# Performance work log

Measured on AMD Instinct MI355X. Metric: run time of the kernel, lower is better.

## Reference

```python
"""Hybrid decoder block: one layer of a parallel-branch (Griffin-style gated merge) trunk.

Layer l (pre-RMSNorm everywhere, plain residual adds):
  h  = x + 0.5 * SwiGLU_1(RMSNorm(x))                      # macaron half-step FFN (before mixing)
  u  = RMSNorm(h);  P = u @ W_in                           # ONE combined input projection
       P columns -> [pool | q | k_cmp v_cmp | k_slc v_slc | k_win v_win | nsa gates | merge gates]
  a  = causal multi-scale pooling mixer (windows 2/4/8/16 per channel group)
  b  = native sparse attention (compressed / gathered top-k blocks / sliding window), NoPE
  m  = sigmoid(gp) * (a @ W_pool_up) + sigmoid(gn) * (b @ W_nsa_up)
  h  = h + m @ W_out                                      # ONE output projection
  h  = h + 0.5 * SwiGLU_2(RMSNorm(h))                      # macaron half-step FFN (after mixing)
out = RMSNorm_final(h)
Inputs: x (BATCH, SEQ, D_MODEL) float32 and per-layer weights stacked on a leading DEPTH axis.
Output: (BATCH, SEQ, D_MODEL).
"""
import jax, jax.numpy as jnp
from jax import lax
import numpy as np

D_MODEL = 2048
BATCH = 2
SEQ = 8192
DEPTH = 1

D_FF = 5632
POOL_WINDOWS = (2, 4, 8, 16)
POOL_GROUPS = 4
POOL_GROUP_DIM = 256
POOL_WIDTH = POOL_GROUPS * POOL_GROUP_DIM
N_HEADS = 16
N_KV_GROUPS = 4
HEADS_PER_GROUP = N_HEADS // N_KV_GROUPS
HEAD_DIM = 128
Q_WIDTH = N_HEADS * HEAD_DIM
KV_WIDTH = N_KV_GROUPS * HEAD_DIM
CMP_BLOCK = 32
CMP_STRIDE = 16
CMP_HIDDEN = 256
SEL_BLOCK = 64
SEL_TOPK = 16
WINDOW = 512
NSA_Q_BLOCK = 64
N_NSA_BRANCHES = 3
FORCE_BONUS = 1000.0
IN_WIDTH = POOL_WIDTH + Q_WIDTH + 6 * KV_WIDTH + N_NSA_BRANCHES * N_HEADS + 2 * D_MODEL
RMS_EPS = 1e-6


def rms_norm(x, g):
    xf = x.astype(jnp.float32)
    y = xf * lax.rsqrt(jnp.mean(xf * xf, axis=-1, keepdims=True) + RMS_EPS)
    return (y * g.astype(jnp.float32)).astype(x.dtype)


def swiglu(x, w_gate, w_up, w_down):
    return (jax.nn.silu(x @ w_gate) * (x @ w_up)) @ w_down


def masked_softmax(s, mask):
    s = jnp.where(mask, s.astype(jnp.float32), -jnp.inf)
    m = jnp.max(s, axis=-1, keepdims=True)
    m = jnp.where(jnp.isfinite(m), m, 0.0)
    p = jnp.exp(s - m)
    return p / jnp.maximum(jnp.sum(p, axis=-1, keepdims=True), 1e-30)


def pool_mixer(xp, pool_w, pool_scale):
    B, S, _ = xp.shape
    xf = xp.astype(jnp.float32)
    csum = jnp.concatenate([jnp.zeros((B, 1, POOL_WIDTH), jnp.float32), jnp.cumsum(xf, axis=1)], axis=1)
    t = jnp.arange(S)
    outs = []
    for gi, win in enumerate(POOL_WINDOWS):
        sl = slice(gi * POOL_GROUP_DIM, (gi + 1) * POOL_GROUP_DIM)
        cg = csum[..., sl]
        lo = jnp.maximum(t + 1 - win, 0)
        cnt = jnp.minimum(t + 1, win).astype(jnp.float32)
        outs.append((cg[:, 1:] - cg[:, lo]) / cnt[None, :, None] - xf[..., sl])
    pooled = jnp.stack(outs, axis=2).astype(xp.dtype)
    y = jnp.einsum('bsgc,gcd->bsgd', pooled, pool_w).reshape(B, S, POOL_WIDTH)
    return y * pool_scale


def compress_blocks(t, pe, w1, w2):
    B, S, G, Dh = t.shape
    n_sub = CMP_BLOCK // CMP_STRIDE
    n_chunk = S // CMP_STRIDE
    n_cmp = n_chunk - n_sub + 1
    c = t.reshape(B, n_chunk, CMP_STRIDE, G, Dh)
    blocks = jnp.concatenate([c[:, i:i + n_cmp] for i in range(n_sub)], axis=2)
    blocks = blocks + pe[None, None, :, None, :]
    flat = jnp.transpose(blocks, (0, 1, 3, 2, 4)).reshape(B, n_cmp, G, CMP_BLOCK * Dh)
    return jax.nn.silu(flat @ w1) @ w2


def nsa_mixer(q, kc, vc, ks, vs, kw, vw, gate_logits, pe_k, pe_v, k_w1, k_w2, v_w1, v_w2):
    B, S = q.shape[0], q.shape[1]
    G, HPG, DH = N_KV_GROUPS, HEADS_PER_GROUP, HEAD_DIM
    q = q.reshape(B, S, G, HPG, DH) * (DH ** -0.5)
    kc, vc, ks, vs, kw, vw = [a.reshape(B, S, G, DH) for a in (kc, vc, ks, vs, kw, vw)]
    gates = jax.nn.sigmoid(gate_logits.reshape(B, S, N_NSA_BRANCHES, G, HPG))

    k_cmp = compress_blocks(kc, pe_k, k_w1, k_w2)
    v_cmp = compress_blocks(vc, pe_v, v_w1, v_w2)
    n_cmp = k_cmp.shape[1]
    cmp_start = jnp.arange(n_cmp) * CMP_STRIDE
    cmp_end = cmp_start + CMP_BLOCK - 1

    n_blk = S // SEL_BLOCK
    n_sel = min(SEL_TOPK, n_blk)
    blk = jnp.arange(n_blk)
    sel_start = blk * SEL_BLOCK
    overlap = ((cmp_start[:, None] <= sel_start[None, :] + SEL_BLOCK - 1)
               & (cmp_end[:, None] >= sel_start[None, :])).astype(jnp.float32)
    ksb = jnp.transpose(ks.reshape(B, n_blk, SEL_BLOCK, G, DH), (0, 3, 1, 2, 4))
    vsb = jnp.transpose(vs.reshape(B, n_blk, SEL_BLOCK, G, DH), (0, 3, 1, 2, 4))
    b_idx = jnp.arange(B)[:, None, None, None]
    g_idx = jnp.arange(G)[None, None, :, None]

    kwp = jnp.pad(kw, ((0, 0), (WINDOW, 0), (0, 0), (0, 0)))
    vwp = jnp.pad(vw, ((0, 0), (WINDOW, 0), (0, 0), (0, 0)))

    def q_block(i):
        s0 = i * NSA_Q_BLOCK
        qb = lax.dynamic_slice_in_dim(q, s0, NSA_Q_BLOCK, axis=1)
        gb = lax.dynamic_slice_in_dim(gates, s0, NSA_Q_BLOCK, axis=1)
        t = s0 + jnp.arange(NSA_Q_BLOCK)

        s_c = jnp.einsum('bqghd,bngd->bqghn', qb, k_cmp)
        m_c = (cmp_end[None, :] <= t[:, None])[None, :, None, None, :]
        p_c = masked_softmax(s_c, m_c)
        o_c = jnp.einsum('bqghn,bngd->bqghd', p_c.astype(v_cmp.dtype), v_cmp)

        imp = jnp.einsum('bqghn,nm->bqgm', p_c, overlap)
        cur = t // SEL_BLOCK
        valid = sel_start[None, :] <= t[:, None]
        forced = (blk[None, :] == 0) | (blk[None, :] == cur[:, None]) | (blk[None, :] == cur[:, None] - 1)
        score = jnp.where(valid[None, :, None, :],
                          imp + jnp.where(forced, FORCE_BONUS, 0.0)[None, :, None, :], -FORCE_BONUS)
        top_v, top_i = lax.top_k(score, n_sel)
        sel_ok = top_v > -1.0
        k_g = ksb[b_idx, g_idx, top_i]
        v_g = vsb[b_idx, g_idx, top_i].reshape(B, NSA_Q_BLOCK, G, n_sel * SEL_BLOCK, DH)
        s_s = jnp.einsum('bqghd,bqgnld->bqghnl', qb, k_g).reshape(B, NSA_Q_BLOCK, G, HPG, n_sel * SEL_BLOCK)
        kpos = (top_i[..., None] * SEL_BLOCK + jnp.arange(SEL_BLOCK)).reshape(B, NSA_Q_BLOCK, G, n_sel * SEL_BLOCK)
        m_s = jnp.repeat(sel_ok, SEL_BLOCK, axis=-1) & (kpos <= t[None, :, None, None])
        p_s = masked_softmax(s_s, m_s[:, :, :, None, :])
        o_s = jnp.einsum('bqghk,bqgkd->bqghd', p_s.astype(v_g.dtype), v_g)

        k_w = lax.dynamic_slice_in_dim(kwp, s0, NSA_Q_BLOCK + WINDOW, axis=1)
        v_w = lax.dynamic_slice_in_dim(vwp, s0, NSA_Q_BLOCK + WINDOW, axis=1)
        kpos_w = s0 - WINDOW + jnp.arange(NSA_Q_BLOCK + WINDOW)
        m_w = ((kpos_w[None, :] <= t[:, None]) & (kpos_w[None, :] > t[:, None] - WINDOW)
               & (kpos_w[None, :] >= 0))[None, :, None, None, :]
        s_w = jnp.einsum('bqghd,bkgd->bqghk', qb, k_w)
        p_w = masked_softmax(s_w, m_w)
        o_w = jnp.einsum('bqghk,bkgd->bqghd', p_w.astype(v_w.dtype), v_w)

        return (gb[:, :, 0, :, :, None] * o_c + gb[:, :, 1, :, :, None] * o_s
                + gb[:, :, 2, :, :, None] * o_w)

    out = lax.map(q_block, jnp.arange(S // NSA_Q_BLOCK))
    return jnp.moveaxis(out, 0, 1).reshape(B, S, Q_WIDTH)


def setup_inputs(seed: int = 0) -> dict:
    key = jax.random.key(seed)
    k = jax.random.split(key, 23)
    L = DEPTH
    f32 = jnp.float32

    def w(kk, shape, fan_in):
        return jax.random.normal(kk, shape, f32) * (fan_in ** -0.5)

    def gain(kk, shape):
        return 1.0 + 0.02 * jax.random.normal(kk, shape, f32)

    return {
        'x': jax.random.normal(k[0], (BATCH, SEQ, D_MODEL), f32),
        'ffn1_norm': gain(k[1], (L, D_MODEL)),
        'ffn1_w_gate': w(k[2], (L, D_MODEL, D_FF), D_MODEL),
        'ffn1_w_up': w(k[3], (L, D_MODEL, D_FF), D_MODEL),
        'ffn1_w_down': w(k[4], (L, D_FF, D_MODEL), D_FF),
        'mix_norm': gain(k[5], (L, D_MODEL)),
        'w_in': w(k[6], (L, D_MODEL, IN_WIDTH), D_MODEL),
        'pool_w': w(k[7], (L, POOL_GROUPS, POOL_GROUP_DIM, POOL_GROUP_DIM), POOL_GROUP_DIM),
        'pool_scale': gain(k[8], (L, POOL_WIDTH)),
        'cmp_pe_k': 0.1 * jax.random.normal(k[9], (L, CMP_BLOCK, HEAD_DIM), f32),
        'cmp_pe_v': 0.1 * jax.random.normal(k[10], (L, CMP_BLOCK, HEAD_DIM), f32),
        'cmp_k_w1': w(k[11], (L, CMP_BLOCK * HEAD_DIM, CMP_HIDDEN), CMP_BLOCK * HEAD_DIM),
        'cmp_k_w2': w(k[12], (L, CMP_HIDDEN, HEAD_DIM), CMP_HIDDEN),
        'cmp_v_w1': w(k[13], (L, CMP_BLOCK * HEAD_DIM, CMP_HIDDEN), CMP_BLOCK * HEAD_DIM),
        'cmp_v_w2': w(k[14], (L, CMP_HIDDEN, HEAD_DIM), CMP_HIDDEN),
        'w_pool_up': w(k[15], (L, POOL_WIDTH, D_MODEL), POOL_WIDTH),
        'w_nsa_up': w(k[16], (L, Q_WIDTH, D_MODEL), Q_WIDTH),
        'w_out': w(k[17], (L, D_MODEL, D_MODEL), D_MODEL),
        'ffn2_norm': gain(k[18], (L, D_MODEL)),
        'ffn2_w_gate': w(k[19], (L, D_MODEL, D_FF), D_MODEL),
        'ffn2_w_up': w(k[20], (L, D_MODEL, D_FF), D_MODEL),
        'ffn2_w_down': w(k[21], (L, D_FF, D_MODEL), D_FF),
        'final_norm': gain(k[22], (D_MODEL,)),
    }


def reference(x, ffn1_norm, ffn1_w_gate, ffn1_w_up, ffn1_w_down, mix_norm, w_in, pool_w, pool_scale,
              cmp_pe_k, cmp_pe_v, cmp_k_w1, cmp_k_w2, cmp_v_w1, cmp_v_w2, w_pool_up, w_nsa_up, w_out,
              ffn2_norm, ffn2_w_gate, ffn2_w_up, ffn2_w_down, final_norm):
    splits = np.cumsum([POOL_WIDTH, Q_WIDTH] + [KV_WIDTH] * 6 + [N_NSA_BRANCHES * N_HEADS, D_MODEL])
    h = x
    for l in range(DEPTH):
        h = h + 0.5 * swiglu(rms_norm(h, ffn1_norm[l]), ffn1_w_gate[l], ffn1_w_up[l], ffn1_w_down[l])
        u = rms_norm(h, mix_norm[l])
        proj = u @ w_in[l]
        (xp, q, kc, vc, ks, vs, kw, vw, nsa_g, g_pool, g_nsa) = jnp.split(proj, splits, axis=-1)
        a = pool_mixer(xp, pool_w[l], pool_scale[l])
        b = nsa_mixer(q, kc, vc, ks, vs, kw, vw, nsa_g, cmp_pe_k[l], cmp_pe_v[l],
                      cmp_k_w1[l], cmp_k_w2[l], cmp_v_w1[l], cmp_v_w2[l])
        merged = jax.nn.sigmoid(g_pool) * (a @ w_pool_up[l]) + jax.nn.sigmoid(g_nsa) * (b @ w_nsa_up[l])
        h = h + merged @ w_out[l]
        h = h + 0.5 * swiglu(rms_norm(h, ffn2_norm[l]), ffn2_w_gate[l], ffn2_w_up[l], ffn2_w_down[l])
    return rms_norm(h, final_norm)
```

## Files before the change

kernel.hip:

```cpp
#include <hip/hip_runtime.h>
#include <hip/hip_cooperative_groups.h>
#include <cstdio>
#include <cstdint>
namespace cg = cooperative_groups;
namespace pg8 {
#define PG8_LAS __attribute__((address_space(3)))
typedef unsigned short bf16_t;
typedef short bf16x8 __attribute__((ext_vector_type(8)));
typedef float f32x4 __attribute__((ext_vector_type(4)));
typedef unsigned u32x4 __attribute__((ext_vector_type(4)));
constexpr int BM = 256, BK = 64, HALF = 128, HTB = HALF * BK * 2  , STAGE_BYTES = 8 * HTB, NXCD = 8, WGM = 8;

__host__ __device__ __forceinline__ int lds_byte(int r, int c) { const int st = (r >> 4) * 2 + (c >> 5), rr = r & 15, cc = c & 31, ob = rr * 64 + cc * 2; return st * 1024 + (ob ^ (((ob >> 9) & 1) << 5)); }
__host__ __device__ __forceinline__ void stage_rc(int b, int& R, int& C) { const int st = b / 1024, sb = b % 1024, swz = sb ^ (((sb >> 9) & 1) << 5); R = (st >> 1) * 16 + swz / 64; C = (st & 1) * 32 + (swz % 64) / 2; }
__host__ __device__ __forceinline__ int perm32(int rho) { const int n = rho >> 4, i = rho & 15; return 8 * (i >> 2) + 4 * n + (i & 3); }

struct Unit { int pm, pn; };
struct Gemm { const bf16_t* A; const bf16_t* Bt; int M, N, K, lda, ldb; int apn  , bdiv, bbytes  ; };

struct StaticOrder {
    int nM, nN, nwg, G, c;
    __host__ __device__ void init(int M, int N, int G_, int c_) { nM = M / BM; nN = N / BM; nwg = nM * nN; G = G_; c = c_; }
    __host__ __device__ bool next(int i, Unit& u) const {
        const long L = (long)i * G + c; if (L >= nwg) return false;
// ... 110 lines not shown
        PG8_STAGE(PG8_SB(0, 0), cB, voffB); PG8_STAGE(PG8_SA(0, 0), cA, voffA); PG8_STAGE(PG8_SB(0, 1), cB + hstepB, voffB); PG8_STAGE(PG8_SA(0, 1), cA + hstepA, voffA);
        if (wr == 1) PG8_BAR;
        PG8_WAIT_V(4); PG8_BAR;
        PG8_STAGE(PG8_SB(1, 0), cB + kstep, voffB); PG8_STAGE(PG8_SA(1, 0), cA + kstep, voffA); PG8_STAGE(PG8_SB(1, 1), cB + hstepB + kstep, voffB);
        PG8_WAIT_V(6); PG8_BAR;
    }
    for (;;) {
        const bool has_next = S.next(ui + 1, nxt);
        const char* nA = has_next ? (const char*)g.A + (size_t)nxt.pm * tstepA + (size_t)nxt.pn * g.apn : cA; const char* nB = has_next ? (const char*)g.Bt + (size_t)nxt.pn * tstepB + (size_t)(nxt.pm / g.bdiv) * g.bbytes : cB;
#pragma nounroll
        for (int t = 0; t < nt; t += 2) {
            const bool last = (t == nt - 2);
            const char* a1 = cA + (size_t)(t + 1) * kstep;
            const char* a2 = last ? nA : cA + (size_t)(t + 2) * kstep; const char* b2 = last ? nB : cB + (size_t)(t + 2) * kstep;
            const char* a3 = a2 + kstep; const char* b3 = b2 + kstep;
            if (last && has_next) S.a_ready(nxt);
            if constexpr (SP2) {
            PG8_LDB(B0, 0, 0); PG8_LDB(B1, 0, 1); PG8_SCHED; PG8_LDA(At, 0, 0); PG8_STAGE(PG8_SA(1, 1), a1 + hstepA, voffA);
            PG8_WAIT_V(8); PG8_WAIT_L(0); PG8_BAR; PG8_MMA(0, 0, At, B0); PG8_MMA(0, 1, At, B1); PG8_BAR; PG8_SCHED;
            PG8_LDA(At, 0, 1); PG8_STAGE(PG8_SB(0, 0), b2, voffB); PG8_STAGE(PG8_SB(0, 1), b2 + hstepB, voffB); PG8_STAGE(PG8_SA(0, 0), a2, voffA);
            PG8_WAIT_V(8); PG8_WAIT_L(0); PG8_BAR; PG8_MMA(1, 0, At, B0); PG8_MMA(1, 1, At, B1); PG8_BAR; PG8_SCHED;
            PG8_LDB(B0, 1, 0); PG8_LDB(B1, 1, 1); PG8_SCHED; PG8_LDA(At, 1, 0); PG8_STAGE(PG8_SA(0, 1), a2 + hstepA, voffA);
            PG8_WAIT_V(8); PG8_WAIT_L(0); PG8_BAR; PG8_MMA(0, 0, At, B0); PG8_MMA(0, 1, At, B1); PG8_BAR; PG8_SCHED;
            PG8_LDA(At, 1, 1); PG8_STAGE(PG8_SB(1, 0), b3, voffB); PG8_STAGE(PG8_SB(1, 1), b3 + hstepB, voffB); PG8_STAGE(PG8_SA(1, 0), a3, voffA);
            PG8_WAIT_V(8); PG8_WAIT_L(0); PG8_BAR; PG8_MMA(1, 0, At, B0); PG8_MMA(1, 1, At, B1); PG8_BAR; PG8_SCHED;
            } else {
            PG8_LDB(B0, 0, 0); PG8_SCHED; PG8_LDA(At, 0, 0); PG8_STAGE(PG8_SA(1, 1), a1 + hstepA, voffA);
            PG8_WAIT_L(8); PG8_BAR; PG8_WAIT_L(0); PG8_MMA(0, 0, At, B0); PG8_BAR; PG8_SCHED;
            PG8_LDB(B1, 0, 1); PG8_STAGE(PG8_SB(0, 0), b2, voffB);
            PG8_BAR; PG8_WAIT_L(0); PG8_MMA(0, 1, At, B1); PG8_BAR;
            PG8_LDA(At, 0, 1); PG8_STAGE(PG8_SA(0, 0), a2, voffA);
            PG8_BAR; PG8_WAIT_L(0); PG8_MMA(1, 0, At, B0); PG8_BAR; PG8_SCHED;
            PG8_STAGE(PG8_SB(0, 1), b2 + hstepB, voffB);
            PG8_WAIT_V(6); PG8_BAR; PG8_MMA(1, 1, At, B1); PG8_BAR;
            PG8_LDB(B0, 1, 0); PG8_SCHED; PG8_LDA(At, 1, 0); PG8_STAGE(PG8_SA(0, 1), a2 + hstepA, voffA);
            PG8_WAIT_L(8); PG8_BAR; PG8_WAIT_L(0); PG8_MMA(0, 0, At, B0); PG8_BAR; PG8_SCHED;
            PG8_LDB(B1, 1, 1); PG8_STAGE(PG8_SB(1, 0), b3, voffB);
            PG8_BAR; PG8_WAIT_L(0); PG8_MMA(0, 1, At, B1); PG8_BAR;
            PG8_LDA(At, 1, 1); PG8_STAGE(PG8_SA(1, 0), a3, voffA);
            PG8_BAR; PG8_WAIT_L(0); PG8_MMA(1, 0, At, B0); PG8_BAR; PG8_SCHED;
            PG8_STAGE(PG8_SB(1, 1), b3 + hstepB, voffB);
            PG8_WAIT_V(6); PG8_BAR; PG8_MMA(1, 1, At, B1); PG8_BAR;
            }
        }
        if constexpr (ALIGN_EPI) { if (wr == 0) PG8_BAR; }
        if constexpr (!Epi::AFTER_DRAIN) { E(acc, cur, wr, wc, fr, fq); S.done(cur); }
        if (!has_next) break;
#pragma unroll
        for (int a = 0; a < 2; ++a)
#pragma unroll
            for (int b = 0; b < 2; ++b)
#pragma unroll
                for (int m = 0; m < 4; ++m)
#pragma unroll
                    for (int n = 0; n < 2; ++n) acc[a][b][m][n] = (f32x4){0.f, 0.f, 0.f, 0.f};
        cur = nxt; cA = nA; cB = nB; ++ui;
        if constexpr (ALIGN_EPI) { if (wr == 1) PG8_BAR; }
    }
    PG8_WAIT_V(0);
    if constexpr (!ALIGN_EPI) { if (wr == 0) PG8_BAR; }
    PG8_BAR;
    if constexpr (Epi::AFTER_DRAIN) { E.fused(acc, cur, wr, wc, fr, fq, lds, wid, lane); S.done(cur); }
#undef PG8_SA
#undef PG8_SB
#undef PG8_STAGE
#undef PG8_LDA
#undef PG8_LDB
#undef PG8_MMA
#undef PG8_WAIT_V
#undef PG8_WAIT_L
#undef PG8_BAR
#undef PG8_SCHED
}
}
namespace nsa {
typedef unsigned short bf16_t;
typedef short bf16x8 __attribute__((ext_vector_type(8)));
typedef short s16x4 __attribute__((ext_vector_type(4)));
typedef float f32x16 __attribute__((ext_vector_type(16)));
typedef float f32x4 __attribute__((ext_vector_type(4)));
typedef unsigned u32x4 __attribute__((ext_vector_type(4)));
constexpr int D = 128, KVBLK = 64, SHM_K = 16384, SHM_V = 16384, SEQ = 8192;
constexpr float SCALE = 0.08838834764831845f, C2 = 1.4426950408889634f * SCALE, THR = 8.f;
constexpr int L_V = 0, L_K = 16384, L_WS = 32768, L_SELM = 34816, L_IMP = 36864, L_END = L_IMP + 64 * 128 * 4;
#define KSWZ(row, colB) ((row) * 256 + ((colB) ^ (((row) & 7) << 4)))
#define SBAR() __builtin_amdgcn_sched_barrier(0)
__device__ __forceinline__ int v_st(int k, int c) { const int kk = (k & ~0xC) | ((k & 4) << 1) | ((k & 8) >> 1); return ((kk >> 3) * 4 + (c >> 5)) * 512 + ((kk & 7) * 32 + (c & 31)) * 2; }
__device__ __forceinline__ int v_rd_base(int lane) { return ((lane & 3) << 3) | (((lane >> 2) & 3) << 6) | (((lane >> 4) & 1) << 5) | (((lane >> 5) & 1) << 8); }
constexpr int v_rd_off(int d0, int ks, int half) { return d0 * 512 + ks * 4096 + half * 2048; }
__device__ __forceinline__ int crow(int r, int hi) { return (r & 3) + 8 * (r >> 2) + 4 * hi; }
__device__ __forceinline__ unsigned cvtpk(float lo, float hi) { unsigned r; asm volatile("v_cvt_pk_bf16_f32 %0, %1, %2" : "=v"(r) : "v"(lo), "v"(hi)); return r; }
__device__ __forceinline__ void mask_tile(f32x16& p0, f32x16& p1, int dq, unsigned W) {
    const float NEG = -__builtin_inff();
#pragma unroll
    for (int r = 0; r < 16; ++r) {
        const int c = (r & 3) + 8 * (r >> 2);
        if ((unsigned)(dq - c) >= W) p0[r] = NEG;
        if ((unsigned)(dq - c - 32) >= W) p1[r] = NEG;
    }
}
__device__ __forceinline__ float rowmax32(const f32x16& p0, const f32x16& p1) {
    float pmax = p0[0];
#pragma unroll
    for (int r = 1; r < 16; ++r) pmax = fmaxf(pmax, p0[r]);
#pragma unroll
    for (int r = 0; r < 16; ++r) pmax = fmaxf(pmax, p1[r]);
    auto rr = __builtin_amdgcn_permlane32_swap(__float_as_uint(pmax), __float_as_uint(pmax), false, false);
    return fmaxf(__uint_as_float(rr[0]), __uint_as_float(rr[1]));
}
__device__ __forceinline__ float rowsum32(const f32x16& p0, const f32x16& p1) {
    float ps = 0.f;
#pragma unroll
    for (int r = 0; r < 16; ++r) ps += p0[r];
#pragma unroll
    for (int r = 0; r < 16; ++r) ps += p1[r];
    auto rr = __builtin_amdgcn_permlane32_swap(__float_as_uint(ps), __float_as_uint(ps), false, false);
    return __uint_as_float(rr[0]) + __uint_as_float(rr[1]);
}
__device__ __forceinline__ void packP(const f32x16& p0, const f32x16& p1, bf16x8& pa0, bf16x8& pa1, bf16x8& pa2, bf16x8& pa3) {
#define PK4(P, B_, OUT) do { unsigned a0 = cvtpk(P[B_+0], P[B_+1]), a1 = cvtpk(P[B_+2], P[B_+3]);                          \
        unsigned b0 = cvtpk(P[B_+4], P[B_+5]), b1 = cvtpk(P[B_+6], P[B_+7]);                                             \
        auto r0 = __builtin_amdgcn_permlane32_swap(a0, b0, false, false); auto r1 = __builtin_amdgcn_permlane32_swap(a1, b1, false, false); \
        u32x4 w = {r0[0], r1[0], r0[1], r1[1]}; OUT = *reinterpret_cast<bf16x8*>(&w); } while (0)
    PK4(p0, 0, pa0); PK4(p0, 8, pa1); PK4(p1, 0, pa2); PK4(p1, 8, pa3);
#undef PK4
}
__device__ __forceinline__ void qkt(f32x16& p0, f32x16& p1, const char* K_lds, int r32, int hi, const bf16x8* qr) {
    p0 = f32x16{}; p1 = f32x16{};
    const char* kb[4];
#pragma unroll
    for (int dd = 0; dd < 4; ++dd) kb[dd] = K_lds + KSWZ(r32, (dd * 16 + hi * 8) * 2);
#pragma unroll
    for (int d0 = 0; d0 < 8; ++d0) { const char* a = kb[d0 & 3] + (d0 >> 2) * 128;
        bf16x8 b0 = *reinterpret_cast<const bf16x8*>(a);
        bf16x8 b1 = *reinterpret_cast<const bf16x8*>(a + 32 * 256);
        p0 = __builtin_amdgcn_mfma_f32_32x32x16_bf16(b0, qr[d0], p0, 0, 0, 0);
        p1 = __builtin_amdgcn_mfma_f32_32x32x16_bf16(b1, qr[d0], p1, 0, 0, 0); }
}
__device__ __forceinline__ void pv_tile(f32x16* o, int vb0, bf16x8 pa0, bf16x8 pa1, bf16x8 pa2, bf16x8 pa3) {
#define TRRD(dst, off) asm volatile("ds_read_b64_tr_b16 %0, %1 offset:%2" : "=&v"(dst) : "v"(vb0), "i"(off) : "memory")
#define PV_D0(d0) do { s16x4 l0, l1, l2, l3, h0, h1, h2, h3; constexpr int b_ = v_rd_off(d0, 0, 0); \
        TRRD(l0, b_); TRRD(h0, b_ + 2048); TRRD(l1, b_ + 4096); TRRD(h1, b_ + 6144); TRRD(l2, b_ + 8192); TRRD(h2, b_ + 10240); TRRD(l3, b_ + 12288); TRRD(h3, b_ + 14336); \
        asm volatile("s_waitcnt lgkmcnt(0)" ::: "memory"); SBAR();   \
        o[d0] = __builtin_amdgcn_mfma_f32_32x32x16_bf16(pa0, (bf16x8){l0[0], l0[1], l0[2], l0[3], h0[0], h0[1], h0[2], h0[3]}, o[d0], 0, 0, 0);   \
        o[d0] = __builtin_amdgcn_mfma_f32_32x32x16_bf16(pa1, (bf16x8){l1[0], l1[1], l1[2], l1[3], h1[0], h1[1], h1[2], h1[3]}, o[d0], 0, 0, 0);   \
        o[d0] = __builtin_amdgcn_mfma_f32_32x32x16_bf16(pa2, (bf16x8){l2[0], l2[1], l2[2], l2[3], h2[0], h2[1], h2[2], h2[3]}, o[d0], 0, 0, 0);   \
        o[d0] = __builtin_amdgcn_mfma_f32_32x32x16_bf16(pa3, (bf16x8){l3[0], l3[1], l3[2], l3[3], h3[0], h3[1], h3[2], h3[3]}, o[d0], 0, 0, 0); } while (0)
    PV_D0(0); PV_D0(1); PV_D0(2); PV_D0(3);
#undef PV_D0
#undef TRRD
}

template <bool STATS, int KIND>
__device__ __forceinline__ void attend(const bf16_t* __restrict__ Kg, const bf16_t* __restrict__ Vg, int j_lo, int j_hi, int pos, unsigned W,
                                       char* lds, const bf16x8* qr, float& m_reg, float& l_reg, f32x16* o, float f_imp, float f_o, int qb) {
    const int tid = threadIdx.x, wid = __builtin_amdgcn_readfirstlane(tid >> 6), lane = tid & 63, r32 = lane & 31, hi = lane >> 5;
    char* V_lds = lds + L_V; char* K_lds = lds + L_K;
    const int sr = tid >> 4, sc = (tid & 15) * 8, vst0 = v_st(sr, sc), vst1 = v_st(32 + sr, sc), kws = KSWZ(sr, sc * 2);
    const int vb0 = (int)(uintptr_t)V_lds + v_rd_base(lane);
    const int qloc = wid * 8 + (r32 >> 2);
    bf16x8 sk0, sk1, sv0, sv1;
#define NSA_GLOAD(j) do { const bf16_t* kp_ = Kg + (size_t)((j) * KVBLK + sr) * D + sc; sk0 = *(const bf16x8*)kp_; sk1 = *(const bf16x8*)(kp_ + 32 * D); \
        if (!STATS) { const bf16_t* vp_ = Vg + (size_t)((j) * KVBLK + sr) * D + sc; sv0 = *(const bf16x8*)vp_; sv1 = *(const bf16x8*)(vp_ + 32 * D); } } while (0)
    if (j_lo < j_hi) NSA_GLOAD(j_lo);
    for (int j = j_lo; j < j_hi; ++j) {
        __syncthreads();
        *(bf16x8*)(K_lds + kws) = sk0; *(bf16x8*)(K_lds + kws + 32 * 256) = sk1;
        if (!STATS) { *(bf16x8*)(V_lds + vst0) = sv0; *(bf16x8*)(V_lds + vst1) = sv1; }
        __syncthreads();
        if (j + 1 < j_hi) NSA_GLOAD(j + 1);
        const int kb = j * KVBLK;
        bool rowsel = true, act = true;
        if (KIND == 2) { const unsigned wsel = ((const unsigned*)(lds + L_SELM))[qloc * 4 + (j >> 5)]; rowsel = ((wsel >> (j & 31)) & 1u) != 0u; act = __any(rowsel); }
        if (act) {
            f32x16 p0, p1;
            qkt(p0, p1, K_lds, r32, hi, qr);
            if (KIND == 2) {
                if (j == qb) mask_tile(p0, p1, pos - kb - 4 * hi, W);
                if (!rowsel) { const float NEG = -__builtin_inff();
#pragma unroll
                    for (int r = 0; r < 16; ++r) { p0[r] = NEG; p1[r] = NEG; } }
            } else mask_tile(p0, p1, pos - kb - 4 * hi, W);
            if (STATS) {
                const float pmax = rowmax32(p0, p1), mn = fmaxf(m_reg, pmax), alpha = __builtin_amdgcn_exp2f((m_reg - mn) * C2), mnL = -mn * C2;
#pragma unroll
                for (int r = 0; r < 16; ++r) { p0[r] = __builtin_amdgcn_exp2f(fmaf(p0[r], C2, mnL)); p1[r] = __builtin_amdgcn_exp2f(fmaf(p1[r], C2, mnL)); }
                l_reg = l_reg * alpha + rowsum32(p0, p1); m_reg = mn;
            } else {
                const float mnL = -m_reg * C2;
#pragma unroll
                for (int r = 0; r < 16; ++r) { p0[r] = __builtin_amdgcn_exp2f(fmaf(p0[r], C2, mnL)); p1[r] = __builtin_amdgcn_exp2f(fmaf(p1[r], C2, mnL)); }
                if (KIND == 1) {
                    float* imp = (float*)(lds + L_IMP) + qloc * 128 + (kb >> 2);
#pragma unroll
                    for (int half = 0; half < 2; ++half)
#pragma unroll
                        for (int i = 0; i < 4; ++i) {
                            const f32x16& P = half ? p1 : p0;
                            float G = ((P[4 * i] + P[4 * i + 1]) + (P[4 * i + 2] + P[4 * i + 3])) * f_imp, L = P[4 * i + 3] * f_imp;
                            G += __shfl_xor(G, 1); G += __shfl_xor(G, 2); L += __shfl_xor(L, 1); L += __shfl_xor(L, 2);
                            const int jl = half * 8 + 2 * i + hi;
                            if ((r32 & 3) == 0) { atomicAdd(imp + jl, G); if ((kb >> 2) + jl + 1 < 128) atomicAdd(imp + jl + 1, L); }
                        }
                }
#pragma unroll
                for (int r = 0; r < 16; ++r) { p0[r] *= f_o; p1[r] *= f_o; }
                bf16x8 pa0, pa1, pa2, pa3;
                packP(p0, p1, pa0, pa1, pa2, pa3);
                pv_tile(o, vb0, pa0, pa1, pa2, pa3);
            }
        }
    }
#undef NSA_GLOAD
}

__device__ __forceinline__ float bf2f(bf16_t v) { return __builtin_bit_cast(float, (unsigned)v << 16); }
__device__ __forceinline__ float sigm(float x) { return __builtin_amdgcn_rcpf(1.f + __builtin_amdgcn_exp2f(-1.4426950408889634f * x)); }

__device__ __forceinline__ void nsa_unit(int b, int g, int qb, const bf16_t* Q, const bf16_t* KV4, const bf16_t* KCMP, const bf16_t* VCMP, const bf16_t* NSAG, bf16_t* OUT, char* lds, bool do_store) {
    const int tid = threadIdx.x, wid = __builtin_amdgcn_readfirstlane(tid >> 6), lane = tid & 63, r32 = lane & 31, hi = lane >> 5;
    const int ql = wid * 8 + (r32 >> 2), h = r32 & 3, t = qb * 64 + ql;
    const size_t row = (size_t)b * SEQ + t;
    bf16x8 qr[8];
    { const bf16_t* qp = Q + row * 2048 + g * 512 + h * 128 + hi * 8;
#pragma unroll
      for (int d0 = 0; d0 < 8; ++d0) qr[d0] = *(const bf16x8*)(qp + d0 * 16); }
    { f32x4* z = (f32x4*)((float*)(lds + L_IMP) + wid * 8 * 128) + lane;
#pragma unroll
      for (int i = 0; i < 4; ++i) z[64 * i] = (f32x4){0.f, 0.f, 0.f, 0.f}; }
    const float gc = sigm(bf2f(NSAG[row * 256 + 0 * 16 + g * 4 + h])), gs = sigm(bf2f(NSAG[row * 256 + 1 * 16 + g * 4 + h])), gw = sigm(bf2f(NSAG[row * 256 + 2 * 16 + g * 4 + h]));
    const int bg = b * 4 + g;
    const size_t TSTR = (size_t)8 * SEQ * D;
    f32x16 comb[4];
#pragma unroll
    for (int d_ = 0; d_ < 4; ++d_) comb[d_] = f32x16{};
    {
        const bf16_t* kc = KCMP + (size_t)bg * 512 * D; const bf16_t* vc = VCMP + (size_t)bg * 512 * D;
        const int nmax = (t - 31) >> 4, jh = (4 * qb + 3 + 63) >> 6;
        float m1 = -1e30f, l1 = 0.f;
        attend<true, 1>(kc, vc, 0, jh, nmax, 0x7fffffffu, lds, qr, m1, l1, comb, 0.f, 0.f, qb);
        const float inv_l = l1 > 0.f ? 1.f / l1 : 0.f;
        attend<false, 1>(kc, vc, 0, jh, nmax, 0x7fffffffu, lds, qr, m1, l1, comb, inv_l, gc * inv_l, qb);
    }
    {
        asm volatile("s_waitcnt lgkmcnt(0)" ::: "memory");
        unsigned* SELM = (unsigned*)(lds + L_SELM);
        const unsigned* IMPu = (const unsigned*)(lds + L_IMP);
        if (qb >= 16) {
            for (int i = 0; i < 8; ++i) {
                const int q = wid * 8 + i;
                const unsigned vlo = IMPu[q * 128 + lane], vhi = IMPu[q * 128 + 64 + lane];
                const bool clo = (lane >= 1) && (lane <= qb - 2), chi = (64 + lane <= qb - 2);
                unsigned T = 0u;
                for (int bit = 30; bit >= 0; --bit) { const unsigned c = T | (1u << bit);
                    const int cnt = __popcll(__ballot(clo && vlo >= c)) + __popcll(__ballot(chi && vhi >= c));
                    if (cnt >= 13) T = c; }
                unsigned long long sel_lo = __ballot(clo && vlo > T), sel_hi = __ballot(chi && vhi > T);
                unsigned long long eq_lo = __ballot(clo && vlo == T), eq_hi = __ballot(chi && vhi == T);
                int need = 13 - __popcll(sel_lo) - __popcll(sel_hi);
                for (; need > 0; --need) {
                    if (eq_lo) { const unsigned long long lb = eq_lo & (0ull - eq_lo); sel_lo |= lb; eq_lo ^= lb; }
                    else if (eq_hi) { const unsigned long long lb = eq_hi & (0ull - eq_hi); sel_hi |= lb; eq_hi ^= lb; }
                }
                sel_lo |= 1ull;
                if (qb - 1 < 64) sel_lo |= 1ull << (qb - 1); else sel_hi |= 1ull << (qb - 1 - 64);
                if (qb < 64) sel_lo |= 1ull << qb; else sel_hi |= 1ull << (qb - 64);
                if (lane == 0) { SELM[q * 4 + 0] = (unsigned)sel_lo; SELM[q * 4 + 1] = (unsigned)(sel_lo >> 32); SELM[q * 4 + 2] = (unsigned)sel_hi; SELM[q * 4 + 3] = (unsigned)(sel_hi >> 32); }
            }
        } else {
            if (lane < 8) { const int q = wid * 8 + lane; SELM[q * 4 + 0] = (2u << qb) - 1u; SELM[q * 4 + 1] = 0u; SELM[q * 4 + 2] = 0u; SELM[q * 4 + 3] = 0u; }
        }
        asm volatile("s_waitcnt lgkmcnt(0)" ::: "memory");
    }
    {
        const bf16_t* ks = KV4 + 0 * TSTR + (size_t)bg * SEQ * D; const bf16_t* vs = KV4 + 1 * TSTR + (size_t)bg * SEQ * D;
        float m = -1e30f, l = 0.f;
        attend<true, 2>(ks, vs, 0, qb + 1, t, 0x7fffffffu, lds, qr, m, l, comb, 0.f, 0.f, qb);
        attend<false, 2>(ks, vs, 0, qb + 1, t, 0x7fffffffu, lds, qr, m, l, comb, 0.f, l > 0.f ? gs / l : 0.f, qb);
    }
    {
        const bf16_t* kw = KV4 + 2 * TSTR + (size_t)bg * SEQ * D; const bf16_t* vw = KV4 + 3 * TSTR + (size_t)bg * SEQ * D;
        const int jl = qb >= 8 ? qb - 8 : 0;
        float m = -1e30f, l = 0.f;
        attend<true, 0>(kw, vw, jl, qb + 1, t, 512u, lds, qr, m, l, comb, 0.f, 0.f, qb);
        attend<false, 0>(kw, vw, jl, qb + 1, t, 512u, lds, qr, m, l, comb, 0.f, l > 0.f ? gw / l : 0.f, qb);
    }
#pragma unroll
    for (int r = 0; r < 16; ++r) { const int wrow = crow(r, hi), oq = wid * 8 + (wrow >> 2), oh = wrow & 3;
        bf16_t* op = OUT + ((size_t)b * SEQ + qb * 64 + oq) * 2048 + g * 512 + oh * 128;
#pragma unroll
        for (int d0 = 0; d0 < 4; ++d0) { const float v = comb[d0][r], vn = __shfl_xor(v, 1);
            if (do_store && (r32 & 1) == 0) *(unsigned*)(op + d0 * 32 + r32) = cvtpk(v, vn); } }
    __syncthreads();
}
#undef KSWZ
#undef SBAR
}
constexpr int NWAVES = 8;
constexpr int SEQ = 8192, M = 2 * SEQ, DM = 2048, FF = 5632, INW_SRC = 10288, INW = 10496, PW = 1024;
constexpr float RMS_EPS = 1e-6f;
constexpr size_t MiB = 1u << 20;
constexpr size_t WS_WIN = 0, WS_WPU = 42 * MiB, WS_WNU = 46 * MiB, WS_WOUT = 54 * MiB, WS_POOLW = 62 * MiB, WS_CW1 = 63 * MiB, WS_CW2 = 67 * MiB;
constexpr size_t WS_PEBP = 68 * MiB, WS_PEB = 68 * MiB + 512 * 1024, WS_HIDC = 69 * MiB, WS_KVCMP = 73 * MiB;
constexpr size_t WS_WGU = 76 * MiB, WS_WD = 120 * MiB, WS_GNSA = 76 * MiB;
constexpr size_t WS_XN = 142 * MiB, WS_POOLED = 142 * MiB, WS_APOOL = 174 * MiB;
constexpr size_t WS_HID = 206 * MiB, WS_XP = 206 * MiB, WS_Q = 238 * MiB, WS_NSAG = 302 * MiB, WS_KV4 = 310 * MiB;
constexpr size_t WS_GPOOL = 382 * MiB, WS_KCVC = 446 * MiB, WS_END = 480 * MiB;
static_assert(WS_WIN + (size_t)INW * DM * 2 <= WS_WPU && WS_WGU + (size_t)2 * FF * DM * 2 <= WS_WD && WS_WD + (size_t)DM * FF * 2 <= WS_XN && WS_GNSA + (size_t)M * DM * 2 <= WS_XN, "ws map 1");
static_assert(WS_HID + (size_t)M * FF * 2 <= WS_GPOOL && WS_KV4 + (size_t)4 * M * 512 * 2 <= WS_GPOOL && WS_NSAG + (size_t)M * 256 * 2 <= WS_KV4 && WS_KCVC + (size_t)2 * M * 512 * 2 + 8192 <= WS_END, "ws map 2");
constexpr int LDS_BYTES = 147456;
#define GAS __attribute__((address_space(1)))
#define LAS __attribute__((address_space(3)))
typedef unsigned short bf16;
typedef unsigned v4u __attribute__((ext_vector_type(4)));
typedef float f32x4 __attribute__((ext_vector_type(4)));
#define LDS_WAIT() asm volatile("s_waitcnt lgkmcnt(0)" ::: "memory")
__device__ __forceinline__ unsigned f2bf(float f) { unsigned u = __builtin_bit_cast(unsigned, f); return (u + 0x7fffu + ((u >> 16) & 1u)) >> 16; }
__device__ __forceinline__ unsigned pk2(float lo, float hi) { return f2bf(lo) | (f2bf(hi) << 16); }
__device__ __forceinline__ float wave_sum(float v) {
#pragma unroll
    for (int o = 1; o < 64; o <<= 1) v += __shfl_xor(v, o);
    return v;
}
__device__ __forceinline__ void transpose_item(const float* W, int K, int N, int c0, int nvalid, bf16* WT, int drow, int k0, LAS float* scr, int lane) {
    const bool cv = (lane & 31) < nvalid;
#pragma unroll
    for (int i = 0; i < 32; ++i) { const int kk = 2 * i + (lane >> 5); scr[kk * 33 + (lane & 31)] = cv ? W[(size_t)(k0 + kk) * N + c0 + (lane & 31)] : 0.f; }
    LDS_WAIT(); asm volatile("" ::: "memory");
    const int c = lane & 7;
#pragma unroll
    for (int j = 0; j < 4; ++j) { const int n = (lane >> 3) + 8 * j; const LAS float* s = scr + (8 * c) * 33 + n;
        v4u o; o.x = pk2(s[0 * 33], s[1 * 33]); o.y = pk2(s[2 * 33], s[3 * 33]); o.z = pk2(s[4 * 33], s[5 * 33]); o.w = pk2(s[6 * 33], s[7 * 33]);
        if (n < nvalid) *(v4u*)(WT + (size_t)(drow + n) * K + k0 + 8 * c) = o; }
    LDS_WAIT(); asm volatile("" ::: "memory");
}
__device__ __forceinline__ void transpose_seg(const float* W, int K, int N, int src0, int ncols, bf16* WT, int drow0, bool gu, LAS float* scr, int lane, int gw, int NGW, int& base) {
    const int nblk = (ncols + 31) >> 5, nitems = (K >> 6) * nblk;
    int first = (gw - base) % NGW; if (first < 0) first += NGW;
    for (int it = first; it < nitems; it += NGW) {
        const int kb = it / nblk, nb = it - kb * nblk, c0 = nb * 32, nv = (ncols - c0) < 32 ? (ncols - c0) : 32;
        const int drow = gu ? (256 * (c0 >> 7) + (c0 & 127) + drow0) : (drow0 + c0);
        transpose_item(W, K, N, src0 + c0, nv, WT, drow, kb * 64, scr, lane);
    }
    base = (base + nitems) % NGW;
}
__device__ __forceinline__ void rms_row_bf16(const float* xrow, const float* g, bf16* orow, int lane) {
    const f32x4* xr = (const f32x4*)xrow + lane; const f32x4* gr = (const f32x4*)g + lane;
    f32x4 v[8]; float s = 0.f;
#pragma unroll
    for (int j = 0; j < 8; ++j) { v[j] = xr[64 * j]; s += (v[j].x * v[j].x + v[j].y * v[j].y) + (v[j].z * v[j].z + v[j].w * v[j].w); }
    const float rs = 1.f / sqrtf(wave_sum(s) * (1.f / DM) + RMS_EPS);
    unsigned long long* o8 = (unsigned long long*)orow + lane;
#pragma unroll
    for (int j = 0; j < 8; ++j) { const f32x4 gg = gr[64 * j];
        o8[64 * j] = (unsigned long long)pk2(v[j].x * rs * gg.x, v[j].y * rs * gg.y) | ((unsigned long long)pk2(v[j].z * rs * gg.z, v[j].w * rs * gg.w) << 32); }
}
__device__ __forceinline__ void rms_row_f32(float* xrow, const float* g, int lane) {
    f32x4* xr = (f32x4*)xrow + lane; const f32x4* gr = (const f32x4*)g + lane;
    f32x4 v[8]; float s = 0.f;
#pragma unroll
    for (int j = 0; j < 8; ++j) { v[j] = xr[64 * j]; s += (v[j].x * v[j].x + v[j].y * v[j].y) + (v[j].z * v[j].z + v[j].w * v[j].w); }
    const float rs = 1.f / sqrtf(wave_sum(s) * (1.f / DM) + RMS_EPS);
#pragma unroll
    for (int j = 0; j < 8; ++j) { const f32x4 gg = gr[64 * j]; xr[64 * j] = (f32x4){v[j].x * rs * gg.x, v[j].y * rs * gg.y, v[j].z * rs * gg.z, v[j].w * rs * gg.w}; }
}
using pg8::u32x4;
struct FWin {
    bf16 *XP, *Q, *KCVC, *KV4, *GPOOL, *GNSA, *NSAG;
    __device__ __forceinline__ void operator()(int row, int col, int pn, pg8::f32x4 v0, pg8::f32x4 v1) const {
        const u32x4 w = pg8::pack8(v0, v1); bf16* dst;
        if (pn < 4) dst = XP + (size_t)row * 1024 + col;
        else if (pn < 12) dst = Q + (size_t)row * 2048 + (col - 1024);
        else if (pn < 24) { const int c = col - 3072, tensor = c >> 9, g = (c >> 7) & 3, d = c & 127, b = row >> 13, t = row & 8191;
            dst = (tensor < 2 ? KCVC + (size_t)tensor * 8 * SEQ * 128 : KV4 + (size_t)(tensor - 2) * 8 * SEQ * 128) + ((size_t)(b * 4 + g) * SEQ + t) * 128 + d; }
        else if (pn < 32) dst = GPOOL + (size_t)row * 2048 + (col - 6144);
// ... 197 lines not shown
```

Measured before the change: 4.994 ms.

## Single-pass online softmax for selected/window branches with double-buffered KV tiles

The selected-block and sliding-window attention branches now use one online-softmax pass with lazy rescaling instead of a separate stats pass followed by an output pass. This roughly halves the K loads and QK^T work for those branches. K/V tiles are double-buffered in LDS, so the next block's global load overlaps compute and each iteration needs one barrier instead of two. Per-branch outputs are normalised and accumulated in a bf16 'park' buffer in LDS, and causal/window masking is skipped on tiles that need none. In exchange the kernel uses more LDS, which may lower occupancy, and intermediate sums are rounded to bf16 between branches.

Measured after the change: 4.590 ms. -8.1%, faster.

```diff
diff --git a/kernel.hip b/kernel.hip
--- a/kernel.hip
+++ b/kernel.hip
@@ -216,7 +216,7 @@
 typedef unsigned u32x4 __attribute__((ext_vector_type(4)));
 constexpr int D = 128, KVBLK = 64, SHM_K = 16384, SHM_V = 16384, SEQ = 8192;
 constexpr float SCALE = 0.08838834764831845f, C2 = 1.4426950408889634f * SCALE, THR = 8.f;
-constexpr int L_V = 0, L_K = 16384, L_WS = 32768, L_SELM = 34816, L_IMP = 36864, L_END = L_IMP + 64 * 128 * 4;
+constexpr int L_KV = 0  , L_WS = 65536, L_SELM = 67584, L_PARK = 69632  , L_IMP = L_PARK  , L_END = L_PARK + 65536;
 #define KSWZ(row, colB) ((row) * 256 + ((colB) ^ (((row) & 7) << 4)))
 #define SBAR() __builtin_amdgcn_sched_barrier(0)
 __device__ __forceinline__ int v_st(int k, int c) { const int kk = (k & ~0xC) | ((k & 4) << 1) | ((k & 8) >> 1); return ((kk >> 3) * 4 + (c >> 5)) * 512 + ((kk & 7) * 32 + (c & 31)) * 2; }
@@ -285,24 +285,27 @@
 #undef TRRD
 }
 
-template <bool STATS, int KIND>
+template <int MODE, int KIND>
 __device__ __forceinline__ void attend(const bf16_t* __restrict__ Kg, const bf16_t* __restrict__ Vg, int j_lo, int j_hi, int pos, unsigned W,
                                        char* lds, const bf16x8* qr, float& m_reg, float& l_reg, f32x16* o, float f_imp, float f_o, int qb) {
+    constexpr bool NEEDV = MODE != 0;
     const int tid = threadIdx.x, wid = __builtin_amdgcn_readfirstlane(tid >> 6), lane = tid & 63, r32 = lane & 31, hi = lane >> 5;
-    char* V_lds = lds + L_V; char* K_lds = lds + L_K;
+    float* al_l = (float*)(lds + L_WS) + wid * 64 + 32;
     const int sr = tid >> 4, sc = (tid & 15) * 8, vst0 = v_st(sr, sc), vst1 = v_st(32 + sr, sc), kws = KSWZ(sr, sc * 2);
-    const int vb0 = (int)(uintptr_t)V_lds + v_rd_base(lane);
+    const int vbase = (int)(uintptr_t)(lds + L_KV + 16384) + v_rd_base(lane);
     const int qloc = wid * 8 + (r32 >> 2);
     bf16x8 sk0, sk1, sv0, sv1;
 #define NSA_GLOAD(j) do { const bf16_t* kp_ = Kg + (size_t)((j) * KVBLK + sr) * D + sc; sk0 = *(const bf16x8*)kp_; sk1 = *(const bf16x8*)(kp_ + 32 * D); \
-        if (!STATS) { const bf16_t* vp_ = Vg + (size_t)((j) * KVBLK + sr) * D + sc; sv0 = *(const bf16x8*)vp_; sv1 = *(const bf16x8*)(vp_ + 32 * D); } } while (0)
-    if (j_lo < j_hi) NSA_GLOAD(j_lo);
+        if (NEEDV) { const bf16_t* vp_ = Vg + (size_t)((j) * KVBLK + sr) * D + sc; sv0 = *(const bf16x8*)vp_; sv1 = *(const bf16x8*)(vp_ + 32 * D); } } while (0)
+#define NSA_SWRITE(b) do { char* kl_ = lds + L_KV + (b) * 32768; *(bf16x8*)(kl_ + kws) = sk0; *(bf16x8*)(kl_ + kws + 32 * 256) = sk1; \
+        if (NEEDV) { *(bf16x8*)(kl_ + 16384 + vst0) = sv0; *(bf16x8*)(kl_ + 16384 + vst1) = sv1; } } while (0)
+    if (j_lo >= j_hi) return;
+    NSA_GLOAD(j_lo); NSA_SWRITE(0);
+    __syncthreads();
     for (int j = j_lo; j < j_hi; ++j) {
-        __syncthreads();
-        *(bf16x8*)(K_lds + kws) = sk0; *(bf16x8*)(K_lds + kws + 32 * 256) = sk1;
-        if (!STATS) { *(bf16x8*)(V_lds + vst0) = sv0; *(bf16x8*)(V_lds + vst1) = sv1; }
-        __syncthreads();
+        const int cur = (j - j_lo) & 1;
         if (j + 1 < j_hi) NSA_GLOAD(j + 1);
+        const char* K_lds = lds + L_KV + cur * 32768;
         const int kb = j * KVBLK;
         bool rowsel = true, act = true;
         if (KIND == 2) { const unsigned wsel = ((const unsigned*)(lds + L_SELM))[qloc * 4 + (j >> 5)]; rowsel = ((wsel >> (j & 31)) & 1u) != 0u; act = __any(rowsel); }
@@ -314,17 +317,18 @@
                 if (!rowsel) { const float NEG = -__builtin_inff();
 #pragma unroll
                     for (int r = 0; r < 16; ++r) { p0[r] = NEG; p1[r] = NEG; } }
-            } else mask_tile(p0, p1, pos - kb - 4 * hi, W);
-            if (STATS) {
+            } else if (KIND == 0) { if (j == qb || j + 8 == qb) mask_tile(p0, p1, pos - kb - 4 * hi, W); }
+            else { if (kb + 63 > 4 * qb - 2) mask_tile(p0, p1, pos - kb - 4 * hi, W); }
+            if (MODE == 0) {
                 const float pmax = rowmax32(p0, p1), mn = fmaxf(m_reg, pmax), alpha = __builtin_amdgcn_exp2f((m_reg - mn) * C2), mnL = -mn * C2;
 #pragma unroll
                 for (int r = 0; r < 16; ++r) { p0[r] = __builtin_amdgcn_exp2f(fmaf(p0[r], C2, mnL)); p1[r] = __builtin_amdgcn_exp2f(fmaf(p1[r], C2, mnL)); }
                 l_reg = l_reg * alpha + rowsum32(p0, p1); m_reg = mn;
             } else {
-                const float mnL = -m_reg * C2;
-#pragma unroll
-                for (int r = 0; r < 16; ++r) { p0[r] = __builtin_amdgcn_exp2f(fmaf(p0[r], C2, mnL)); p1[r] = __builtin_amdgcn_exp2f(fmaf(p1[r], C2, mnL)); }
-                if (KIND == 1) {
+                if (MODE == 1) {
+                    const float mnL = -m_reg * C2;
+#pragma unroll
+                    for (int r = 0; r < 16; ++r) { p0[r] = __builtin_amdgcn_exp2f(fmaf(p0[r], C2, mnL)); p1[r] = __builtin_amdgcn_exp2f(fmaf(p1[r], C2, mnL)); }
                     float* imp = (float*)(lds + L_IMP) + qloc * 128 + (kb >> 2);
 #pragma unroll
                     for (int half = 0; half < 2; ++half)
@@ -336,16 +340,50 @@
                             const int jl = half * 8 + 2 * i + hi;
                             if ((r32 & 3) == 0) { atomicAdd(imp + jl, G); if ((kb >> 2) + jl + 1 < 128) atomicAdd(imp + jl + 1, L); }
                         }
+#pragma unroll
+                    for (int r = 0; r < 16; ++r) { p0[r] *= f_o; p1[r] *= f_o; }
+                } else {
+                    const float pmax = rowmax32(p0, p1); float mn, alpha;
+                    if (__all((pmax - m_reg) * SCALE <= THR)) { mn = m_reg; alpha = 1.f; }
+                    else { mn = fmaxf(m_reg, pmax); alpha = __builtin_amdgcn_exp2f((m_reg - mn) * C2); m_reg = mn; }
+                    const float mnL = -mn * C2;
+#pragma unroll
+                    for (int r = 0; r < 16; ++r) { p0[r] = __builtin_amdgcn_exp2f(fmaf(p0[r], C2, mnL)); p1[r] = __builtin_amdgcn_exp2f(fmaf(p1[r], C2, mnL)); }
+                    l_reg = l_reg * alpha + rowsum32(p0, p1);
+                    if (__any(alpha < 1.f)) { asm volatile("s_waitcnt lgkmcnt(0)" ::: "memory"); if (hi == 0) al_l[r32] = alpha; asm volatile("s_waitcnt lgkmcnt(0)" ::: "memory");
+#pragma unroll
+                        for (int r = 0; r < 16; ++r) { const float a = al_l[crow(r, hi)];
+#pragma unroll
+                            for (int d_ = 0; d_ < 4; ++d_) o[d_][r] *= a; }
+                        asm volatile("s_waitcnt lgkmcnt(0)" ::: "memory"); }
                 }
-#pragma unroll
-                for (int r = 0; r < 16; ++r) { p0[r] *= f_o; p1[r] *= f_o; }
                 bf16x8 pa0, pa1, pa2, pa3;
                 packP(p0, p1, pa0, pa1, pa2, pa3);
-                pv_tile(o, vb0, pa0, pa1, pa2, pa3);
+                pv_tile(o, vbase + cur * 32768, pa0, pa1, pa2, pa3);
             }
         }
+        if (j + 1 < j_hi) NSA_SWRITE(cur ^ 1);
+        __syncthreads();
     }
 #undef NSA_GLOAD
+#undef NSA_SWRITE
+}
+template <int STEP>
+__device__ __forceinline__ void fold(const f32x16* o, float f, char* lds, int wid, int r32, int hi, bf16_t* orow0  , bool do_store) {
+    float* li_l = (float*)(lds + L_WS) + wid * 64;
+    unsigned* park = (unsigned*)(lds + L_PARK + wid * 8192);
+    asm volatile("s_waitcnt lgkmcnt(0)" ::: "memory");
+    if (hi == 0) li_l[r32] = f;
+    asm volatile("s_waitcnt lgkmcnt(0)" ::: "memory");
+#pragma unroll
+    for (int r = 0; r < 16; ++r) { const int wrow = crow(r, hi); const float a = li_l[wrow];
+#pragma unroll
+        for (int d0 = 0; d0 < 4; ++d0) { float v = o[d0][r] * a, vn = __shfl_xor(v, 1);
+            if ((r32 & 1) == 0) { const int idx = wrow * 64 + d0 * 16 + (r32 >> 1);
+                if (STEP > 0) { const unsigned u = park[idx]; v += __builtin_bit_cast(float, u << 16); vn += __builtin_bit_cast(float, u & 0xffff0000u); }
+                if (STEP < 2) park[idx] = cvtpk(v, vn);
+                else if (do_store) *(unsigned*)(orow0 + (size_t)(wid * 8 + (wrow >> 2)) * 2048 + (wrow & 3) * 128 + d0 * 32 + r32) = cvtpk(v, vn); } } }
+    asm volatile("s_waitcnt lgkmcnt(0)" ::: "memory");
 }
 
 __device__ __forceinline__ float bf2f(bf16_t v) { return __builtin_bit_cast(float, (unsigned)v << 16); }
@@ -365,16 +403,16 @@
     const float gc = sigm(bf2f(NSAG[row * 256 + 0 * 16 + g * 4 + h])), gs = sigm(bf2f(NSAG[row * 256 + 1 * 16 + g * 4 + h])), gw = sigm(bf2f(NSAG[row * 256 + 2 * 16 + g * 4 + h]));
     const int bg = b * 4 + g;
     const size_t TSTR = (size_t)8 * SEQ * D;
-    f32x16 comb[4];
-#pragma unroll
-    for (int d_ = 0; d_ < 4; ++d_) comb[d_] = f32x16{};
+    f32x16 o[4];
+#pragma unroll
+    for (int d_ = 0; d_ < 4; ++d_) o[d_] = f32x16{};
     {
         const bf16_t* kc = KCMP + (size_t)bg * 512 * D; const bf16_t* vc = VCMP + (size_t)bg * 512 * D;
         const int nmax = (t - 31) >> 4, jh = (4 * qb + 3 + 63) >> 6;
         float m1 = -1e30f, l1 = 0.f;
-        attend<true, 1>(kc, vc, 0, jh, nmax, 0x7fffffffu, lds, qr, m1, l1, comb, 0.f, 0.f, qb);
+        attend<0, 1>(kc, vc, 0, jh, nmax, 0x7fffffffu, lds, qr, m1, l1, o, 0.f, 0.f, qb);
         const float inv_l = l1 > 0.f ? 1.f / l1 : 0.f;
-        attend<false, 1>(kc, vc, 0, jh, nmax, 0x7fffffffu, lds, qr, m1, l1, comb, inv_l, gc * inv_l, qb);
+        attend<1, 1>(kc, vc, 0, jh, nmax, 0x7fffffffu, lds, qr, m1, l1, o, inv_l, gc * inv_l, qb);
     }
     {
         asm volatile("s_waitcnt lgkmcnt(0)" ::: "memory");
@@ -406,25 +444,24 @@
         }
         asm volatile("s_waitcnt lgkmcnt(0)" ::: "memory");
     }
+    __syncthreads();
+    fold<0>(o, 1.f, lds, wid, r32, hi, nullptr, false);
     {
         const bf16_t* ks = KV4 + 0 * TSTR + (size_t)bg * SEQ * D; const bf16_t* vs = KV4 + 1 * TSTR + (size_t)bg * SEQ * D;
+#pragma unroll
+        for (int d_ = 0; d_ < 4; ++d_) o[d_] = f32x16{};
         float m = -1e30f, l = 0.f;
-        attend<true, 2>(ks, vs, 0, qb + 1, t, 0x7fffffffu, lds, qr, m, l, comb, 0.f, 0.f, qb);
-        attend<false, 2>(ks, vs, 0, qb + 1, t, 0x7fffffffu, lds, qr, m, l, comb, 0.f, l > 0.f ? gs / l : 0.f, qb);
+        attend<2, 2>(ks, vs, 0, qb + 1, t, 0x7fffffffu, lds, qr, m, l, o, 0.f, 0.f, qb);
+        fold<1>(o, l > 0.f ? gs / l : 0.f, lds, wid, r32, hi, nullptr, false);
     }
     {
         const bf16_t* kw = KV4 + 2 * TSTR + (size_t)bg * SEQ * D; const bf16_t* vw = KV4 + 3 * TSTR + (size_t)bg * SEQ * D;
-        const int jl = qb >= 8 ? qb - 8 : 0;
+#pragma unroll
+        for (int d_ = 0; d_ < 4; ++d_) o[d_] = f32x16{};
         float m = -1e30f, l = 0.f;
-        attend<true, 0>(kw, vw, jl, qb + 1, t, 512u, lds, qr, m, l, comb, 0.f, 0.f, qb);
-        attend<false, 0>(kw, vw, jl, qb + 1, t, 512u, lds, qr, m, l, comb, 0.f, l > 0.f ? gw / l : 0.f, qb);
-    }
-#pragma unroll
-    for (int r = 0; r < 16; ++r) { const int wrow = crow(r, hi), oq = wid * 8 + (wrow >> 2), oh = wrow & 3;
-        bf16_t* op = OUT + ((size_t)b * SEQ + qb * 64 + oq) * 2048 + g * 512 + oh * 128;
-#pragma unroll
-        for (int d0 = 0; d0 < 4; ++d0) { const float v = comb[d0][r], vn = __shfl_xor(v, 1);
-            if (do_store && (r32 & 1) == 0) *(unsigned*)(op + d0 * 32 + r32) = cvtpk(v, vn); } }
+        attend<2, 0>(kw, vw, qb >= 8 ? qb - 8 : 0, qb + 1, t, 512u, lds, qr, m, l, o, 0.f, 0.f, qb);
+        fold<2>(o, l > 0.f ? gw / l : 0.f, lds, wid, r32, hi, OUT + ((size_t)b * SEQ + qb * 64) * 2048 + g * 512, do_store);
+    }
     __syncthreads();
 }
 #undef KSWZ
```
